# Optimization experiments

Measured on AMD Instinct MI355X. Metric: run time of the kernel, lower is better.

Reference implementation:

```python
import math
import jax, jax.numpy as jnp
from jax import lax

D_MODEL = 1024
BATCH = 32
SEQ = 256
DEPTH = 2
DEC_BATCH = 2
DEC_SEQ = 4096
PAST_LEN = 256

GRID_W = 64
N_GROUPS = 4
GROUP_W = D_MODEL // N_GROUPS
D_MIX = N_GROUPS * GROUP_W
HEAD_DIM = 64
N_HEADS_GROUP = GROUP_W // HEAD_DIM
N_SEGMENTS = 10
W_IN_COLS = N_SEGMENTS * GROUP_W
CONV_K = 31
NA_WIN_R = 8
NA_WIN_C = 16
DIFF_SUB = HEAD_DIM // 2
ROPE_BASE = 10000.0
CHUNK = 128
Q_BLOCK = 128
PEER_HEADS = 8
PEER_NKEYS = 128
PEER_EXPERTS = PEER_NKEYS * PEER_NKEYS
PEER_DKEY = 256
PEER_TOPK = 16
TOKEN_BLOCK = 128
EPS = 1e-6
NEG = -1e30


def rms_norm(x, g):
    xf = x.astype(jnp.float32)
    y = xf * lax.rsqrt(jnp.mean(xf * xf, axis=-1, keepdims=True) + EPS)
    return (y * g.astype(jnp.float32)).astype(x.dtype)


def layer_norm(x, g, b):
    xf = x.astype(jnp.float32)
    mu = jnp.mean(xf, axis=-1, keepdims=True)
    xc = xf - mu
    y = xc * lax.rsqrt(jnp.mean(xc * xc, axis=-1, keepdims=True) + EPS)
    return (y * g.astype(jnp.float32) + b.astype(jnp.float32)).astype(x.dtype)


def adaln(cond, w_mod, b_mod):
    m = jax.nn.silu(cond) @ w_mod + b_mod
    return tuple(jnp.split(m[:, None, :], 6, axis=-1))


def split_heads(x):
    B, L, _ = x.shape
    return x.reshape(B, L, N_HEADS_GROUP, HEAD_DIM).transpose(0, 2, 1, 3)


def merge_heads(x):
    B, H, L, d = x.shape
    return x.transpose(0, 2, 1, 3).reshape(B, L, H * d)


def rope_1d(x, pos):
    half = x.shape[-1] // 2
    inv = ROPE_BASE ** (-jnp.arange(half, dtype=jnp.float32) / half)
    ang = pos[:, None] * inv[None, :]
    cos = jnp.cos(ang).astype(x.dtype)
    sin = jnp.sin(ang).astype(x.dtype)
    x1, x2 = x[..., :half], x[..., half:]
    return jnp.concatenate([x1 * cos - x2 * sin, x1 * sin + x2 * cos], axis=-1)


def axial_rope(x):
    t = jnp.arange(x.shape[-2])
    rows = (t // GRID_W).astype(jnp.float32)
    cols = (t % GRID_W).astype(jnp.float32)
    h = x.shape[-1] // 2
    return jnp.concatenate([rope_1d(x[..., :h], rows), rope_1d(x[..., h:], cols)], axis=-1)


def sweep_queries(fn, *qs):
    B, H, L, _ = qs[0].shape
    nb = L // Q_BLOCK
    blocks = tuple(q.reshape(B, H, nb, Q_BLOCK, q.shape[-1]).transpose(2, 0, 1, 3, 4) for q in qs)
    out = lax.map(lambda qb: fn(*qb), blocks)
    return out.transpose(1, 2, 0, 3, 4).reshape(B, H, L, out.shape[-1])


def softmax_attend(q, k, v):
    scale = q.shape[-1] ** -0.5
    def blk(qb):
        s = jnp.einsum('bhqd,bhkd->bhqk', qb, k).astype(jnp.float32) * scale
        p = jax.nn.softmax(s, axis=-1)
        return jnp.einsum('bhqk,bhkd->bhqd', p.astype(v.dtype), v)
    return sweep_queries(blk, q)


def diff_attend(q1, q2, k1, k2, v, lam):
    scale = DIFF_SUB ** -0.5
    def blk(q1b, q2b):
        s1 = jnp.einsum('bhqd,bhkd->bhqk', q1b, k1).astype(jnp.float32) * scale
        s2 = jnp.einsum('bhqd,bhkd->bhqk', q2b, k2).astype(jnp.float32) * scale
        a = jax.nn.softmax(s1, axis=-1) - lam * jax.nn.softmax(s2, axis=-1)
        return jnp.einsum('bhqk,bhkd->bhqd', a.astype(v.dtype), v)
    return sweep_queries(blk, q1, q2)


def neighbourhood_attend(q, k, v, ck, cv, rel_bias):
    B, H, S, d = q.shape
    rows = S // GRID_W
    wr = min(NA_WIN_R, rows)
    r = jnp.arange(rows)
    r0 = jnp.clip(r - wr // 2, 0, rows - wr)
    row_idx = r0[:, None] + jnp.arange(wr)[None, :]
    dr = row_idx - r[:, None]
    c = jnp.arange(GRID_W)
    c0 = jnp.clip(c - NA_WIN_C // 2, 0, GRID_W - NA_WIN_C)
    in_win = (c[None, :] >= c0[:, None]) & (c[None, :] < c0[:, None] + NA_WIN_C)
    dc_idx = jnp.clip(c[None, :] - c[:, None] + NA_WIN_C - 1, 0, 2 * NA_WIN_C - 2)
    rb = rel_bias[:, dr + NA_WIN_R - 1]
    bias = jnp.take(rb, dc_idx, axis=-1).transpose(0, 1, 3, 2, 4)
    qg = q.reshape(B, H, rows, GRID_W, d)
    kg = k.reshape(B, H, rows, GRID_W, d)[:, :, row_idx]
    vg = v.reshape(B, H, rows, GRID_W, d)[:, :, row_idx]
    scale = d ** -0.5
    s_loc = jnp.einsum('bhrqd,bhrwkd->bhrqwk', qg, kg).astype(jnp.float32) * scale + bias[None].astype(jnp.float32)
    s_loc = jnp.where(in_win[:, None, :], s_loc, NEG)
    s_ctx = jnp.einsum('bhrqd,bhmd->bhrqm', qg, ck).astype(jnp.float32) * scale
    n_loc = wr * GRID_W
    s = jnp.concatenate([s_loc.reshape(B, H, rows, GRID_W, n_loc), s_ctx], axis=-1)
    p = jax.nn.softmax(s, axis=-1).astype(v.dtype)
    p_loc = p[..., :n_loc].reshape(B, H, rows, GRID_W, wr, GRID_W)
    o = (jnp.einsum('bhrqwk,bhrwkd->bhrqd', p_loc, vg)
         + jnp.einsum('bhrqm,bhmd->bhrqd', p[..., n_loc:], cv))
    return o.reshape(B, H, S, d)


def conv_module(a, gate, w, b, ln_g, ln_b):
    y = a * jax.nn.sigmoid(gate)
    y = lax.conv_general_dilated(y, w[:, None, :], window_strides=(1,), padding='SAME',
                                 dimension_numbers=('NWC', 'WIO', 'NWC'),
                                 feature_group_count=GROUP_W) + b
    return jax.nn.silu(layer_norm(y, ln_g, ln_b))


def chunk_gmlp(u, v, ln_g, ln_b, ws, bs):
    u = jax.nn.gelu(u)
    v = layer_norm(jax.nn.gelu(v), ln_g, ln_b)
    B, L, _ = v.shape
    vg = v.reshape(B, L // CHUNK, CHUNK, N_HEADS_GROUP, GROUP_W // N_HEADS_GROUP)
    s = jnp.einsum('gij,bnjgc->bnigc', ws, vg) + bs.T[None, None, :, :, None]
    return u * s.reshape(B, L, GROUP_W)


def peer_ffn(h, wq, sub_keys, pu, pv):
    B, L, D = h.shape
    hb = h.reshape((B * L) // TOKEN_BLOCK, TOKEN_BLOCK, D)
    def blk(xb):
        q = (xb @ wq).reshape(TOKEN_BLOCK, PEER_HEADS, 2, PEER_DKEY // 2)
        s = jnp.einsum('thpk,pnk->thpn', q, sub_keys).astype(jnp.float32)
        sv, si = lax.top_k(s, PEER_TOPK)
        cand_s = (sv[:, :, 0, :, None] + sv[:, :, 1, None, :]).reshape(TOKEN_BLOCK, PEER_HEADS, PEER_TOPK * PEER_TOPK)
        cand_i = (si[:, :, 0, :, None] * PEER_NKEYS + si[:, :, 1, None, :]).reshape(TOKEN_BLOCK, PEER_HEADS, PEER_TOPK * PEER_TOPK)
        top_s, pos = lax.top_k(cand_s, PEER_TOPK)
        eidx = jnp.take_along_axis(cand_i, pos, axis=-1)
        g = jax.nn.softmax(top_s, axis=-1)
        a = jnp.einsum('thkd,td->thk', pu[eidx], xb)
        w = (jax.nn.gelu(a.astype(jnp.float32)) * g).astype(xb.dtype)
        return jnp.einsum('thk,thkd->td', w, pv[eidx])
    return lax.map(blk, hb).reshape(B, L, D)


def trunk_layer(x, mod, p, lam_init, ctx_kv=None):
    latent = ctx_kv is not None
    B, L, _ = x.shape
    sh1, sc1, g1, sh2, sc2, g2 = mod
    h = rms_norm(x, p['norm1']) * (1 + sc1) + sh1
    parts = jnp.split(h @ p['w_in'], N_SEGMENTS, axis=-1)
    conv_o = conv_module(parts[0], parts[1], p['conv_w'], p['conv_b'], p['conv_ln_g'], p['conv_ln_b'])
    nq = rms_norm(split_heads(parts[2]), p['na_qn'])
    nk = rms_norm(split_heads(parts[3]), p['na_kn'])
    nv = split_heads(parts[4])
    if latent:
        na_o = neighbourhood_attend(nq, nk, nv, ctx_kv[0], ctx_kv[1], p['na_bias'])
    else:
        na_o = softmax_attend(nq, nk, nv)
    sub = (B, N_HEADS_GROUP, L, 2, DIFF_SUB)
    dq = rms_norm(split_heads(parts[5]).reshape(sub), p['diff_qn'])
    dk = rms_norm(split_heads(parts[6]).reshape(sub), p['diff_kn'])
    dv = split_heads(parts[7])
    dq1, dq2, dk1, dk2 = dq[..., 0, :], dq[..., 1, :], dk[..., 0, :], dk[..., 1, :]
    if latent:
        ck, cv = ctx_kv[2], ctx_kv[3]
        dq1, dq2 = axial_rope(dq1), axial_rope(dq2)
        dk1 = jnp.concatenate([axial_rope(dk1), ck[..., :DIFF_SUB]], axis=2)
        dk2 = jnp.concatenate([axial_rope(dk2), ck[..., DIFF_SUB:]], axis=2)
        dvals = jnp.concatenate([dv, cv], axis=2)
    else:
        dvals = dv
    dl = p['diff_lambda'].astype(jnp.float32)
    lam = jnp.exp(jnp.sum(dl[0] * dl[1])) - jnp.exp(jnp.sum(dl[2] * dl[3])) + lam_init
    diff_o = diff_attend(dq1, dq2, dk1, dk2, dvals, lam)
    diff_o = rms_norm(diff_o, p['diff_subln']) * (1.0 - lam_init)
    gm_o = chunk_gmlp(parts[8], parts[9], p['gmlp_ln_g'], p['gmlp_ln_b'], p['gmlp_ws'], p['gmlp_bs'])
    mixed = jnp.concatenate([conv_o, merge_heads(na_o), merge_heads(diff_o), gm_o], axis=-1) @ p['w_out']
    x = x + g1 * mixed
    h2 = rms_norm(x, p['norm2']) * (1 + sc2) + sh2
    x = x + g2 * peer_ffn(h2, p['peer_wq'], p['peer_sub_keys'], p['peer_u'], p['peer_v'])
    if latent:
        return x, None
    dk_flat = dk.reshape(B, N_HEADS_GROUP, L, HEAD_DIM)
    return x, (jnp.stack([nk, nv], axis=1), jnp.stack([dk_flat, dv], axis=1))


def setup_inputs(seed: int = 0) -> dict:
    key = jax.random.key(seed)
    ks = iter(jax.random.split(key, 40))
    def nrm(shape, s):
        return jax.random.normal(next(ks), shape, jnp.float32) * s
    cache_shape = (DEC_BATCH, DEPTH, 2, N_HEADS_GROUP, PAST_LEN, HEAD_DIM)
    return {
        'x_prompt': nrm((BATCH, SEQ, D_MODEL), 1.0),
        'x_sample': nrm((DEC_BATCH, DEC_SEQ, D_MODEL), 1.0),
        'cache_na_kv': nrm(cache_shape, 1.0),
        'cache_diff_kv': nrm(cache_shape, 1.0),
        'c': nrm((DEC_BATCH, D_MODEL), 1.0),
        'c_ctx': nrm((D_MODEL,), 1.0),
        'w_mod': nrm((DEPTH, D_MODEL, 6 * D_MODEL), 0.5 * D_MODEL ** -0.5),
        'b_mod': nrm((DEPTH, 6 * D_MODEL), 0.02),
        'norm1_g': 1.0 + nrm((DEPTH, D_MODEL), 0.1),
        'norm2_g': 1.0 + nrm((DEPTH, D_MODEL), 0.1),
        'w_in': nrm((DEPTH, D_MODEL, W_IN_COLS), D_MODEL ** -0.5),
        'conv_w': nrm((DEPTH, CONV_K, GROUP_W), CONV_K ** -0.5),
        'conv_b': nrm((DEPTH, GROUP_W), 0.02),
        'conv_ln_g': 1.0 + nrm((DEPTH, GROUP_W), 0.1),
        'conv_ln_b': nrm((DEPTH, GROUP_W), 0.02),
        'na_qn_g': 1.0 + nrm((DEPTH, HEAD_DIM), 0.1),
        'na_kn_g': 1.0 + nrm((DEPTH, HEAD_DIM), 0.1),
        'na_rel_bias': nrm((DEPTH, N_HEADS_GROUP, 2 * NA_WIN_R - 1, 2 * NA_WIN_C - 1), 0.1),
        'diff_qn_g': 1.0 + nrm((DEPTH, DIFF_SUB), 0.1),
        'diff_kn_g': 1.0 + nrm((DEPTH, DIFF_SUB), 0.1),
        'diff_lambda': nrm((DEPTH, 4, DIFF_SUB), 0.1),
# ... rest of the reference not shown
```

## Files before the change

kernel.hip:

```cpp
#include <hip/hip_runtime.h>
#include <hip/hip_cooperative_groups.h>
#include <cstdio>
namespace cg = cooperative_groups;

#define DI __device__ __forceinline__
typedef unsigned short u16;
typedef unsigned int u32;
using bf16x8 = __attribute__((ext_vector_type(8))) short;
using f32x16 = __attribute__((ext_vector_type(16))) float;
using u32x4 = __attribute__((ext_vector_type(4))) unsigned;
using u32x2 = __attribute__((ext_vector_type(2))) unsigned;
#define MFMA32(a, b, c) __builtin_amdgcn_mfma_f32_32x32x16_bf16((a), (b), (c), 0, 0, 0)

#ifndef PROBE_EPI4
#define PROBE_EPI4 1
#endif
#ifndef PROBE_EPI2
#define PROBE_EPI2 1
#endif
#ifndef EXTRA_SYNCS
#define EXTRA_SYNCS 0
#endif
#ifndef DUP_PHASE
#define DUP_PHASE -1
// ... 49 lines not shown
constexpr size_t OFF_WQB = OFF_BAR + 16384;
constexpr size_t WS_END = OFF_WQB + 8388608;

constexpr size_t OUT_NAKV = 16777216;
constexpr size_t OUT_DKV = 25165824;

struct Params {
  const float* in[31];
  float* out;
  unsigned char* ws;
};

DI int tid_opaque() { int t = threadIdx.x; asm volatile("" : "+v"(t)); return t; }
typedef __bf16 bf16x2_t __attribute__((ext_vector_type(2)));
typedef float f32x2_t __attribute__((ext_vector_type(2)));
DI u32 f2bf(float x) { u32 u = __float_as_uint(x); u += 0x7fffu + ((u >> 16) & 1u); return u >> 16; }
DI u32 pack2(float a, float b) { f32x2_t v = {a, b}; return __builtin_bit_cast(u32, __builtin_convertvector(v, bf16x2_t)); }
DI float bf_lo(u32 p) { return __uint_as_float(p << 16); }
DI float bf_hi(u32 p) { return __uint_as_float(p & 0xffff0000u); }
DI float bf1(u16 v) { return __uint_as_float(((u32)v) << 16); }
DI float sigmoid_f(float x) { return __builtin_amdgcn_rcpf(1.f + __expf(-x)); }
DI float gelu_f(float x) {
  float u = 0.7978845608028654f * (x + 0.044715f * x * x * x);
  float e = __expf(2.f * u);
  float t = 1.f - 2.f * __builtin_amdgcn_rcpf(e + 1.f);
  return 0.5f * x * (1.f + t);
}
DI int crow(int i, int h) { return (i & 3) + 8 * (i >> 2) + 4 * h; }
DI int clampi(int v, int lo, int hi) { return v < lo ? lo : (v > hi ? hi : v); }
DI void st8(u16* dst, const float* v) {
  u32x4 o; o[0] = pack2(v[0], v[1]); o[1] = pack2(v[2], v[3]); o[2] = pack2(v[4], v[5]); o[3] = pack2(v[6], v[7]);
  *(u32x4*)dst = o;
}
DI float swz_xor(float v, int d) {
  int r;
  if (d == 1) r = __builtin_amdgcn_ds_swizzle(__float_as_int(v), (1 << 10) | 0x1F);
  else if (d == 2) r = __builtin_amdgcn_ds_swizzle(__float_as_int(v), (2 << 10) | 0x1F);
  else if (d == 4) r = __builtin_amdgcn_ds_swizzle(__float_as_int(v), (4 << 10) | 0x1F);
  else if (d == 8) r = __builtin_amdgcn_ds_swizzle(__float_as_int(v), (8 << 10) | 0x1F);
  else r = __builtin_amdgcn_ds_swizzle(__float_as_int(v), (16 << 10) | 0x1F);
  return __int_as_float(r);
}
DI float wave_sum(float v) {
#pragma unroll
  for (int d = 32; d >= 1; d >>= 1) v += __shfl_xor(v, d);
  return v;
}
DI const float* xin_row(const Params& p, int l, int t) {
  if (l == 0) return t < TP ? p.in[0] + (size_t)t * 1024 : p.in[1] + (size_t)(t - TP) * 1024;
  return p.out + (size_t)t * 1024;
}
DI int mod_row(int t) { return t < TP ? 0 : 1 + ((t - TP) >> 12); }
template <typename Tp> DI Tp* wsp(const Params& p, size_t off) { return (Tp*)(p.ws + off); }

DI void transpose_tile(const float* src, u16* dst, int K, int N, int k0, int n0, float* t) {
  const int tid = tid_opaque();
#pragma unroll
  for (int i = 0; i < 16; ++i) {
    int k = i * 4 + (tid >> 6), n = tid & 63;
    t[k * 65 + n] = src[(size_t)(k0 + k) * N + n0 + n];
  }
  __syncthreads();
  {
    int n = tid >> 2, kq = (tid & 3) * 16;
    float v[16];
#pragma unroll
    for (int j = 0; j < 16; ++j) v[j] = t[(kq + j) * 65 + n];
    u16* d = dst + (size_t)(n0 + n) * K + k0 + kq;
    st8(d, v); st8(d + 8, v + 8);
  }
  __syncthreads();
}

DI void convert_range(const float* src, u16* dst, size_t n8) {
  size_t stride = (size_t)gridDim.x * 256;
  const int tid_ = tid_opaque();
  for (size_t i = (size_t)blockIdx.x * 256 + tid_; i < n8; i += stride) {
    float4 a = ((const float4*)src)[2 * i], b = ((const float4*)src)[2 * i + 1];
    u32x4 o; o[0] = pack2(a.x, a.y); o[1] = pack2(a.z, a.w); o[2] = pack2(b.x, b.y); o[3] = pack2(b.z, b.w);
    ((u32x4*)dst)[i] = o;
  }
}

DI void quant_rows64(const float* src, unsigned char* dst, float* rscale, int row0) {
  const int tid_ = tid_opaque();
  const int lane = tid_ & 63;
  const int nrows = row0 + 64, nw = 1;
#pragma nounroll
  for (int rb = row0 + (tid_ >> 6) * 16; rb < row0 + (tid_ >> 6) * 16 + 16; rb += 2) {
    float4 v[2][4];
    float am[2];
#pragma unroll
    for (int u = 0; u < 2; ++u) {
      const int row = rb + u * nw;
      const float* s = src + (size_t)(row < nrows ? row : rb) * 1024 + lane * 16;
      float a = 0.f;
#pragma unroll
      for (int i = 0; i < 4; ++i) {
        v[u][i] = *(const float4*)(s + i * 4);
        a = fmaxf(a, fmaxf(fmaxf(fabsf(v[u][i].x), fabsf(v[u][i].y)), fmaxf(fabsf(v[u][i].z), fabsf(v[u][i].w))));
      }
      am[u] = a;
    }
#pragma unroll
    for (int u = 0; u < 2; ++u) {
#pragma unroll
      for (int d = 32; d >= 1; d >>= 1) am[u] = fmaxf(am[u], __shfl_xor(am[u], d));
    }
#pragma unroll
    for (int u = 0; u < 2; ++u) {
      const int row = rb + u * nw;
      if (row < nrows) {
        const float sc = am[u] > 0.f ? 6.f / am[u] : 0.f;
        u32x2 o;
#pragma unroll
        for (int hh = 0; hh < 2; ++hh) {
          u32 pk = 0u;
          pk = __builtin_amdgcn_cvt_scalef32_pk_fp4_f32(pk, v[u][2 * hh].x * sc, v[u][2 * hh].y * sc, 1.0f, 0);
          pk = __builtin_amdgcn_cvt_scalef32_pk_fp4_f32(pk, v[u][2 * hh].z * sc, v[u][2 * hh].w * sc, 1.0f, 1);
          pk = __builtin_amdgcn_cvt_scalef32_pk_fp4_f32(pk, v[u][2 * hh + 1].x * sc, v[u][2 * hh + 1].y * sc, 1.0f, 2);
          pk = __builtin_amdgcn_cvt_scalef32_pk_fp4_f32(pk, v[u][2 * hh + 1].z * sc, v[u][2 * hh + 1].w * sc, 1.0f, 3);
          o[hh] = pk;
        }
        *(u32x2*)(dst + (size_t)row * 512 + lane * 8) = o;
        if (lane == 0) rscale[row] = am[u] * (1.f / 6.f);
      }
    }
  }
}

DI void transpose_item(const Params& p, int item, float* sf) {
  const float* src; u16* dst; int N, it;
  if (item < 1280) { it = item; N = 2560; src = p.in[10]; dst = wsp<u16>(p, OFF_WTIN); }
  else if (item < 1792) { it = item - 1280; N = 1024; src = p.in[26]; dst = wsp<u16>(p, OFF_WTOUT); }
  else { it = item - 1792; N = 2048; src = p.in[27]; dst = wsp<u16>(p, OFF_WTQ); }
  int per_layer = 16 * (N / 64);
  int l = it / per_layer, r = it % per_layer;
  int kt = r / (N / 64), nt = r % (N / 64);
  transpose_tile(src + (size_t)l * 1024 * N, dst + (size_t)l * 1024 * N, 1024, N, kt * 64, nt * 64, sf);
}

DI void phase0(const Params& p, unsigned char* smem) {
  const int tid = tid_opaque(), bid = blockIdx.x, nb = gridDim.x;
  float* sf = (float*)smem;
  if (bid == 0 && tid < 8) wsp<int>(p, OFF_CTR)[tid] = 0;
  for (int i = tid; i < 3072; i += 256) {
    int r = i >> 10, k = i & 1023;
    float c = (r == 0) ? p.in[5][k] : p.in[4][(r - 1) * 1024 + k];
    sf[i] = c * sigmoid_f(c);
  }
  __syncthreads();
  for (int item = bid; item < 384; item += nb) {
    const int l = item / 192, n0 = (item % 192) * 32, col = tid & 31, kg = tid >> 5;
    float a0 = 0.f, a1 = 0.f, a2 = 0.f;
    const float* wm = p.in[6] + (size_t)l * 1024 * 6144 + n0 + col;
    for (int k0 = kg * 128; k0 < kg * 128 + 128; k0 += 16) {
      float w[16];
#pragma unroll
      for (int j = 0; j < 16; ++j) w[j] = wm[(size_t)(k0 + j) * 6144];
#pragma unroll
      for (int j = 0; j < 16; ++j) { a0 += sf[k0 + j] * w[j]; a1 += sf[1024 + k0 + j] * w[j]; a2 += sf[2048 + k0 + j] * w[j]; }
    }
    float* red = sf + 3072;
    red[(kg * 3 + 0) * 32 + col] = a0; red[(kg * 3 + 1) * 32 + col] = a1; red[(kg * 3 + 2) * 32 + col] = a2;
    __syncthreads();
    if (tid < 96) {
      int r = tid >> 5, c = tid & 31;
      float s = 0.f;
#pragma unroll
      for (int g = 0; g < 8; ++g) s += red[(g * 3 + r) * 32 + c];
      wsp<float>(p, OFF_MOD)[(size_t)(l * 3 + r) * 6144 + n0 + c] = s + p.in[7][l * 6144 + n0 + c];
    }
    __syncthreads();
  }
  __syncthreads();
  for (int item = bid; item < 640; item += nb) transpose_item(p, item, sf);
  convert_range(p.in[27], wsp<u16>(p, OFF_WQB), (size_t)2 * 1024 * 2048 / 8);
  convert_range(p.in[28], wsp<u16>(p, OFF_SUBK), (size_t)2 * 2 * 128 * 128 / 8);
  convert_range(p.in[24], wsp<u16>(p, OFF_GWS), (size_t)2 * 4 * 128 * 128 / 8);
  {
    size_t stride = (size_t)nb * 256;
    for (size_t i = (size_t)bid * 256 + tid; i < 262144; i += stride) {
      int d = i & 63, m = (i >> 6) & 255, bl_h = (int)(i >> 14);
      int blv = bl_h >> 2, hh = bl_h & 3;
      size_t sk = ((((size_t)blv * 2 + 0) * 4 + hh) * 256 + m) * 64 + d;
      size_t sv = ((((size_t)blv * 2 + 1) * 4 + hh) * 256 + m) * 64 + d;
      size_t dv = ((size_t)bl_h * 64 + d) * 256 + m;
      wsp<u16>(p, OFF_CKNA)[i] = (u16)f2bf(p.in[2][sk]);
      wsp<u16>(p, OFF_CVNA)[dv] = (u16)f2bf(p.in[2][sv]);
      wsp<u16>(p, OFF_CKD)[i] = (u16)f2bf(p.in[3][sk]);
      wsp<u16>(p, OFF_CVD)[dv] = (u16)f2bf(p.in[3][sv]);
    }
  }
  if (bid == (nb > 1 ? 1 : 0)) {
    for (int i = tid; i < 512; i += 256) {
      int pos = i >> 3, k = i & 7;
      const float invs[8] = {1.0f, 0.31622776601683794f, 0.1f, 0.031622776601683794f, 0.01f, 0.0031622776601683794f, 0.001f, 0.00031622776601683794f};
      float inv = invs[0];
#pragma unroll
      for (int q = 1; q < 8; ++q) inv = (k == q) ? invs[q] : inv;
      float ang = (float)pos * inv;
      float rev = ang * 0.15915494309189535f;
      rev = rev - floorf(rev);
      wsp<float>(p, OFF_ROPE)[i * 2 + 0] = __builtin_amdgcn_cosf(rev);
      wsp<float>(p, OFF_ROPE)[i * 2 + 1] = __builtin_amdgcn_sinf(rev);
    }
  }
}
// ... 570 lines not shown
    const u16* rowp = gv + (size_t)(t0 + tid) * 256;
    float s = 0.f;
    for (int q = 0; q < 32; ++q) {
      u32x4 v = *(const u32x4*)(rowp + q * 8);
#pragma unroll
      for (int j = 0; j < 4; ++j) s += bf_lo(v[j]) + bf_hi(v[j]);
    }
    float mu = s * (1.f / 256.f);
    float vs = 0.f;
    for (int q = 0; q < 32; ++q) {
      u32x4 v = *(const u32x4*)(rowp + q * 8);
#pragma unroll
      for (int j = 0; j < 4; ++j) { float a = bf_lo(v[j]) - mu, bq = bf_hi(v[j]) - mu; vs += a * a + bq * bq; }
    }
    smu[tid] = mu; srs[tid] = rsqrtf(vs * (1.f / 256.f) + EPS);
  }
  __syncthreads();
  {
    const int j = tid & 127, chalf = tid >> 7;
    const float mu = smu[j], rs = srs[j];
    const u16* rowp = gv + (size_t)(t0 + j) * 256 + g * 64 + chalf * 32;
    const float* lg = p.in[22] + l * 256 + g * 64 + chalf * 32;
    const float* lb = p.in[23] + l * 256 + g * 64 + chalf * 32;
#pragma unroll
    for (int q = 0; q < 4; ++q) {
      u32x4 v = *(const u32x4*)(rowp + q * 8);
#pragma unroll
      for (int jj = 0; jj < 4; ++jj) {
        int c0 = q * 8 + jj * 2;
        float a = (bf_lo(v[jj]) - mu) * rs * lg[c0] + lb[c0];
        float bq = (bf_hi(v[jj]) - mu) * rs * lg[c0 + 1] + lb[c0 + 1];
        vnT[(chalf * 32 + c0) * 136 + j] = (u16)f2bf(a);
        vnT[(chalf * 32 + c0 + 1) * 136 + j] = (u16)f2bf(bq);
      }
    }
  }
  __syncthreads();
  f32x16 acc[2];
#pragma unroll
  for (int nt = 0; nt < 2; ++nt)
#pragma unroll
    for (int i = 0; i < 16; ++i) acc[nt][i] = 0.f;
  const u16* wsg = wsp<u16>(p, OFF_GWS) + ((size_t)(l * 4 + g) * 128 + w * 32 + r) * 128;
#pragma unroll
  for (int ks = 0; ks < 8; ++ks) {
    bf16x8 a = *(const bf16x8*)(wsg + ks * 16 + 8 * h);
#pragma unroll
    for (int nt = 0; nt < 2; ++nt) {
      bf16x8 bq = *(const bf16x8*)(vnT + (nt * 32 + r) * 136 + ks * 16 + 8 * h);
      acc[nt] = MFMA32(a, bq, acc[nt]);
    }
  }
  const float* bs = p.in[25] + (size_t)(l * 4 + g) * 128;
  u16* mix = wsp<u16>(p, OFF_MIX);
#pragma unroll
  for (int nt = 0; nt < 2; ++nt)
#pragma unroll
    for (int i = 0; i < 16; ++i) {
      int ir = w * 32 + crow(i, h), cc = nt * 32 + r;
      float u = bf1(gu[(size_t)(t0 + ir) * 256 + g * 64 + cc]);
      mix[(size_t)(t0 + ir) * 1024 + 768 + g * 64 + cc] = (u16)f2bf(u * (acc[nt][i] + bs[ir]));
    }
  __syncthreads();
}

DI void phase_mix(const Params& p, int l, unsigned char* smem, int rep = 0) {
  int* ctr = wsp<int>(p, OFF_CTR) + l + 2 * rep;
  int* sitem = (int*)(smem + SMEM_BYTES - 16);
  while (true) {
    __syncthreads();
    if (threadIdx.x == 0) *sitem = atomicAdd(ctr, 1);
    __syncthreads();
    const int item = *sitem;
    __syncthreads();
    if (item >= (l == 0 ? 3104 : 2560)) break;
    if (item < 256) { if (MIXMASK & 1) attn_item<3>(p, l, item, smem); }
    else if (item < 512) { if (MIXMASK & 2) attn_item<1>(p, l, item - 256, smem); }
    else if (item < 768) { if (MIXMASK & 4) attn_item<2>(p, l, item - 512, smem); }
    else if (item < 1024) { if (MIXMASK & 8) attn_item<0>(p, l, item - 768, smem); }
    else if (item < 1536) { if (MIXMASK & 16) gmlp_item(p, l, item - 1024, smem); }
    else if (item < 2048) { if (MIXMASK & 32) conv_item(p, l, item - 1536, smem); }
    else if (item < 2560) {
      const int q = item - 2048, tab = q >> 8, row0 = l * 16384 + (q & 255) * 64;
      quant_rows64(p.in[tab == 0 ? 29 : 30], p.ws + (tab == 0 ? OFF_PU : OFF_PV), wsp<float>(p, tab == 0 ? OFF_SU : OFF_SV), row0);
    } else if (item < 2816) {
      fusedwq_item(p, item - 2560, smem);
    } else {
#pragma nounroll
      for (int j = 0; j < 4; ++j) {
        const int tt = (item - 2816) * 4 + j;
        const int ti = tt < 512 ? 1280 + tt : 640 + (tt - 512);
        transpose_item(p, ti, (float*)smem);
      }
    }
  }
}

DI void phase_outproj(const Params& p, int l, unsigned char* smem) {
  const int tid = tid_opaque(), lane = tid & 63, w = tid >> 6, r = lane & 31, h = lane >> 5;
  const int wm = w >> 1, wn = w & 1;
  const u16* A = wsp<u16>(p, OFF_MIX);
  const u16* Bt = wsp<u16>(p, OFF_WTOUT) + (size_t)l * 1024 * 1024;
  float* xmid = wsp<float>(p, OFF_XMID);
  GemmPre pre;
  gemm_prefetch(tid, A, Bt, 1024, ((int)blockIdx.x >> 3) * 128, ((int)blockIdx.x & 7) * 128, pre);
  for (int tile = blockIdx.x; tile < 128 * 8; tile += gridDim.x) {
    int mt_ = tile >> 3, nt_ = tile & 7;
    const int m0 = mt_ * 128, n0 = nt_ * 128;
    f32x16 acc[2][2];
    gemm_main<true>(tid, A, Bt, 1024, m0, n0, (u16*)smem, acc, 0, 0, &pre);
    { const int nx = tile + gridDim.x; if (nx < 128 * 8) gemm_prefetch(tid, A, Bt, 1024, (nx >> 3) * 128, (nx & 7) * 128, pre); }
    const float* g1 = wsp<float>(p, OFF_MOD) + (size_t)(l * 3 + mod_row(m0)) * 6144 + 2048;
    acc_to_lds<132>(tid, acc, (float*)smem);
    __syncthreads();
    {
      const float* Ct = (const float*)smem;
      const int c = (tid & 31) * 4;
      const float4 gv = *(const float4*)(g1 + n0 + c);
#pragma unroll
      for (int it = 0; it < 16; ++it) {
        const int row = it * 8 + (tid >> 5), m = m0 + row;
        const float4 cv = *(const float4*)(Ct + row * 132 + c);
        const float4 xv = *(const float4*)(xin_row(p, l, m) + n0 + c);
        *(float4*)(xmid + (size_t)m * 1024 + n0 + c) = make_float4(xv.x + gv.x * cv.x, xv.y + gv.y * cv.y, xv.z + gv.z * cv.z, xv.w + gv.w * cv.w);
      }
    }
  }
}

DI void ins16(float (&Lst)[16], float key) {
#pragma unroll
  for (int j = 15; j >= 1; --j) Lst[j] = __builtin_amdgcn_fmed3f(key, Lst[j - 1], Lst[j]);
  Lst[0] = fmaxf(key, Lst[0]);
}

DI void phase_peerq(const Params& p, int l, unsigned char* smem) {
  const int tid = tid_opaque(), lane = tid & 63, w = tid >> 6, r = lane & 31, h = lane >> 5;
  const int wm = w >> 1, wn = w & 1;
  const u16* A = wsp<u16>(p, OFF_H);
  const u16* Bt = wsp<u16>(p, OFF_WTQ) + (size_t)l * 2048 * 1024;
  u16* sQ = (u16*)smem;
  u16* sS = sQ + 128 * 136;
  float* Ct = (float*)smem;
  u32* tmpl = (u32*)(smem + 66048);
  float* ltmp = wsp<float>(p, OFF_LTMP) + (size_t)blockIdx.x * 4096;
  GemmPre pre;
  gemm_prefetch(tid, A, Bt, 1024, ((int)blockIdx.x >> 3) * 128, (((int)blockIdx.x & 7) * 2) * 128, pre);
  for (int item = blockIdx.x; item < 1024; item += gridDim.x) {
    const int m0 = (item >> 3) * 128, hd = item & 7;
#pragma nounroll
    for (int pp = 0; pp < 2; ++pp) {
      f32x16 acc[2][2];
      gemm_main<true>(tid, A, Bt, 1024, m0, (hd * 2 + pp) * 128, (u16*)smem, acc, 0, 0, &pre);
      {
        const int nitem = pp == 0 ? item : item + (int)gridDim.x, npp = pp ^ 1;
        if (nitem < 1024) gemm_prefetch(tid, A, Bt, 1024, (nitem >> 3) * 128, ((nitem & 7) * 2 + npp) * 128, pre);
      }
      acc_to_lds(tid, acc, Ct);
      __syncthreads();
      const int row = tid & 127, half = tid >> 7;
      float Lc[16];
#pragma unroll
      for (int j = 0; j < 16; ++j) Lc[j] = -INFINITY;
#pragma nounroll
      for (int j0 = 0; j0 < 64; j0 += 8) {
#pragma unroll
        for (int jj = 0; jj < 8; ++jj) {
// ... 42 lines not shown
          }
        }
      }
      float ev[16]; int ei[16];
      float mx = 0.f, den = 0.f;
#pragma unroll
      for (int k = 0; k < 16; ++k) {
        u32 code = __float_as_uint(Tl[k]) & 255u;
        u32 ka = lists[(row * 2 + 0) * 16 + (code >> 4)];
        u32 kb = lists[(row * 2 + 1) * 16 + (code & 15u)];
        float s = __uint_as_float(ka & 0xffffff80u) + __uint_as_float(kb & 0xffffff80u);
        if (k == 0) mx = s;
        float e = __expf(s - mx);
        ev[k] = e; den += e;
        ei[k] = (int)((ka & 127u) * 128u + (kb & 127u));
      }
      const float rden = 1.f / den;
      int* eo = wsp<int>(p, OFF_EIDX) + ((size_t)(m0 + row) * 8 + hd) * 16;
      float* go = wsp<float>(p, OFF_GATE) + ((size_t)(m0 + row) * 8 + hd) * 16;
#pragma unroll
      for (int k = 0; k < 16; k += 4) {
        *(int4*)(eo + k) = make_int4(ei[k], ei[k + 1], ei[k + 2], ei[k + 3]);
        *(float4*)(go + k) = make_float4(ev[k] * rden, ev[k + 1] * rden, ev[k + 2] * rden, ev[k + 3] * rden);
      }
    }
  }
}

typedef float f32x2 __attribute__((ext_vector_type(2)));
typedef _Float16 h2_t __attribute__((ext_vector_type(2)));
DI float dot16f4h(const u32x2& a, const h2_t (&hh)[8]) {
  float s = 0.f;
  s = __builtin_amdgcn_fdot2(__builtin_amdgcn_cvt_scalef32_pk_f16_fp4(a[0], 1.0f, 0), hh[0], s, false);
  s = __builtin_amdgcn_fdot2(__builtin_amdgcn_cvt_scalef32_pk_f16_fp4(a[0], 1.0f, 1), hh[1], s, false);
  s = __builtin_amdgcn_fdot2(__builtin_amdgcn_cvt_scalef32_pk_f16_fp4(a[0], 1.0f, 2), hh[2], s, false);
  s = __builtin_amdgcn_fdot2(__builtin_amdgcn_cvt_scalef32_pk_f16_fp4(a[0], 1.0f, 3), hh[3], s, false);
  s = __builtin_amdgcn_fdot2(__builtin_amdgcn_cvt_scalef32_pk_f16_fp4(a[1], 1.0f, 0), hh[4], s, false);
  s = __builtin_amdgcn_fdot2(__builtin_amdgcn_cvt_scalef32_pk_f16_fp4(a[1], 1.0f, 1), hh[5], s, false);
  s = __builtin_amdgcn_fdot2(__builtin_amdgcn_cvt_scalef32_pk_f16_fp4(a[1], 1.0f, 2), hh[6], s, false);
  s = __builtin_amdgcn_fdot2(__builtin_amdgcn_cvt_scalef32_pk_f16_fp4(a[1], 1.0f, 3), hh[7], s, false);
  return s;
}
DI float dot16f4(const u32x2& a, const float (&hf)[16]) {
  f32x2 s = {0.f, 0.f};
#pragma unroll
  for (int q = 0; q < 2; ++q) {
#pragma unroll
    for (int b = 0; b < 4; ++b) {
      f32x2 e;
      if (b == 0) e = __builtin_amdgcn_cvt_scalef32_pk_f32_fp4(a[q], 1.0f, 0);
      else if (b == 1) e = __builtin_amdgcn_cvt_scalef32_pk_f32_fp4(a[q], 1.0f, 1);
      else if (b == 2) e = __builtin_amdgcn_cvt_scalef32_pk_f32_fp4(a[q], 1.0f, 2);
      else e = __builtin_amdgcn_cvt_scalef32_pk_f32_fp4(a[q], 1.0f, 3);
      f32x2 hv = {hf[8 * q + 2 * b], hf[8 * q + 2 * b + 1]};
      s = __builtin_elementwise_fma(e, hv, s);
    }
  }
  return s[0] + s[1];
}

DI void phase_peer(const Params& p, int l, unsigned char* smem) {
  const int tid = tid_opaque(), lane = tid & 63, w = tid >> 6;
  const int gw = blockIdx.x * 4 + w, nw = gridDim.x * 4;
  const unsigned char* PU = p.ws + OFF_PU + (size_t)l * 16384 * 512;
  const unsigned char* PV = p.ws + OFF_PV + (size_t)l * 16384 * 512;
  const float* SU = wsp<float>(p, OFF_SU) + l * 16384;
  const float* SV = wsp<float>(p, OFF_SV) + l * 16384;
  u16* H = wsp<u16>(p, OFF_H);
  const int* EI = wsp<int>(p, OFF_EIDX);
  const float* GT = wsp<float>(p, OFF_GATE);
  const float* xmid = wsp<float>(p, OFF_XMID);
  float* wbuf = (float*)smem + w * 1024;
  const __amdgpu_buffer_rsrc_t rsU = __builtin_amdgcn_make_buffer_rsrc((void*)PU, (short)0, 16384 * 512, 0x00020000);
  const __amdgpu_buffer_rsrc_t rsV = __builtin_amdgcn_make_buffer_rsrc((void*)PV, (short)0, 16384 * 512, 0x00020000);
  const unsigned loff8 = (unsigned)lane * 8u;
  const bool b0 = lane & 1, b1 = lane & 2, b2 = lane & 4, b3 = lane & 8, b4 = lane & 16;
  const int l31 = lane & 31;
#pragma nounroll
  for (int tb = gw; tb < T; tb += nw * 8) {
#pragma nounroll
    for (int i = 0; i < 8; ++i) {
      const int t = tb + i * nw;
      if (t >= T) break;
      h2_t hf[8];
      {
        u32x4 ha = *(const u32x4*)(H + (size_t)t * 1024 + lane * 16);
        u32x4 hb = *(const u32x4*)(H + (size_t)t * 1024 + lane * 16 + 8);
#pragma unroll
        for (int q = 0; q < 4; ++q) {
          h2_t x = {(_Float16)bf_lo(ha[q]), (_Float16)bf_hi(ha[q])}; hf[q] = x;
          h2_t y = {(_Float16)bf_lo(hb[q]), (_Float16)bf_hi(hb[q])}; hf[4 + q] = y;
        }
      }
      int e8[8];
#pragma unroll
      for (int hd = 0; hd < 8; ++hd) e8[hd] = EI[(size_t)t * 128 + hd * 16 + (lane & 15)];
      u32x2 ruA[16], ruB[16];
#define P1_LOAD(R, HD) { _Pragma("unroll") for (int k = 0; k < 16; ++k) { const int ek = __builtin_amdgcn_readlane(e8[HD], k); R[k] = __builtin_bit_cast(u32x2, __builtin_amdgcn_raw_buffer_load_b64(rsU, (int)loff8, ek * 512, 0)); } }
#define P1_COMP(R, HD) { \
        const float g = GT[(size_t)t * 128 + (HD) * 16 + (lane & 15)]; \
        const float su = SU[e8[HD]], sv = SV[e8[HD]]; \
        float part[16]; \
        _Pragma("unroll") for (int k = 0; k < 16; ++k) part[k] = dot16f4h(R[k], hf); \
        float q8[8], q4[4], q2[2], q1; \
        _Pragma("unroll") for (int j = 0; j < 8; ++j) { float keep = b0 ? part[2 * j + 1] : part[2 * j]; float send = b0 ? part[2 * j] : part[2 * j + 1]; q8[j] = keep + swz_xor(send, 1); } \
        _Pragma("unroll") for (int j = 0; j < 4; ++j) { float keep = b1 ? q8[2 * j + 1] : q8[2 * j]; float send = b1 ? q8[2 * j] : q8[2 * j + 1]; q4[j] = keep + swz_xor(send, 2); } \
        _Pragma("unroll") for (int j = 0; j < 2; ++j) { float keep = b2 ? q4[2 * j + 1] : q4[2 * j]; float send = b2 ? q4[2 * j] : q4[2 * j + 1]; q2[j] = keep + swz_xor(send, 4); } \
        { float keep = b3 ? q2[1] : q2[0]; float send = b3 ? q2[0] : q2[1]; q1 = keep + swz_xor(send, 8); } \
        q1 += swz_xor(q1, 16); \
        q1 += __shfl_xor(q1, 32); \
        const float wgt = gelu_f(q1 * su) * g * sv; \
        if (lane < 16) wbuf[i * 128 + (HD) * 16 + lane] = wgt; }
      P1_LOAD(ruA, 0)
#pragma unroll
      for (int hd = 0; hd < 8; hd += 2) {
        P1_LOAD(ruB, hd + 1)
        P1_COMP(ruA, hd)
        if (hd + 2 < 8) P1_LOAD(ruA, hd + 2)
        P1_COMP(ruB, hd + 1)
      }
#undef P1_LOAD
#undef P1_COMP
    }
#pragma nounroll
    for (int i = 0; i < 8; ++i) {
      const int t = tb + i * nw;
      if (t >= T) break;
      float acc[16];
#pragma unroll
      for (int j = 0; j < 16; ++j) acc[j] = 0.f;
      int e8[8];
#pragma unroll
      for (int hd = 0; hd < 8; ++hd) e8[hd] = EI[(size_t)t * 128 + hd * 16 + (lane & 15)];
      u32x2 rvA[16], rvB[16];
#define P2_LOAD(R, HD) { _Pragma("unroll") for (int k = 0; k < 16; ++k) { const int ek = __builtin_amdgcn_readlane(e8[HD], k); R[k] = __builtin_bit_cast(u32x2, __builtin_amdgcn_raw_buffer_load_b64(rsV, (int)loff8, ek * 512, 0)); } }
#define P2_COMP(R, HD) { \
        const float wgt = wbuf[i * 128 + (HD) * 16 + (lane & 15)]; \
        _Pragma("unroll") for (int k = 0; k < 16; ++k) { \
          const float wk = __uint_as_float(__builtin_amdgcn_readlane(__float_as_uint(wgt), k)); \
          _Pragma("unroll") for (int q = 0; q < 2; ++q) { \
            f32x2 e0 = __builtin_amdgcn_cvt_scalef32_pk_f32_fp4(R[k][q], 1.0f, 0); \
            f32x2 e1 = __builtin_amdgcn_cvt_scalef32_pk_f32_fp4(R[k][q], 1.0f, 1); \
            f32x2 e2 = __builtin_amdgcn_cvt_scalef32_pk_f32_fp4(R[k][q], 1.0f, 2); \
            f32x2 e3 = __builtin_amdgcn_cvt_scalef32_pk_f32_fp4(R[k][q], 1.0f, 3); \
            acc[8 * q] += wk * e0[0]; acc[8 * q + 1] += wk * e0[1]; acc[8 * q + 2] += wk * e1[0]; acc[8 * q + 3] += wk * e1[1]; \
            acc[8 * q + 4] += wk * e2[0]; acc[8 * q + 5] += wk * e2[1]; acc[8 * q + 6] += wk * e3[0]; acc[8 * q + 7] += wk * e3[1]; } } }
      P2_LOAD(rvA, 0)
#pragma unroll
      for (int hd = 0; hd < 8; hd += 2) {
        P2_LOAD(rvB, hd + 1)
        P2_COMP(rvA, hd)
        if (hd + 2 < 8) P2_LOAD(rvA, hd + 2)
        P2_COMP(rvB, hd + 1)
      }
#undef P2_LOAD
#undef P2_COMP
      const float* g2 = wsp<float>(p, OFF_MOD) + (size_t)(l * 3 + mod_row(t)) * 6144 + 5120;
      float* yo = p.out + (size_t)t * 1024;
      const float* xm = xmid + (size_t)t * 1024;
      float ss = 0.f;
#pragma unroll
      for (int q = 0; q < 4; ++q) {
        int n = lane * 16 + q * 4;
        float4 x0 = *(const float4*)(xm + n);
        float4 ga = *(const float4*)(g2 + n);
        acc[4 * q] = x0.x + ga.x * acc[4 * q]; acc[4 * q + 1] = x0.y + ga.y * acc[4 * q + 1];
        acc[4 * q + 2] = x0.z + ga.z * acc[4 * q + 2]; acc[4 * q + 3] = x0.w + ga.w * acc[4 * q + 3];
        *(float4*)(yo + n) = make_float4(acc[4 * q], acc[4 * q + 1], acc[4 * q + 2], acc[4 * q + 3]);
        ss += acc[4 * q] * acc[4 * q] + acc[4 * q + 1] * acc[4 * q + 1] + acc[4 * q + 2] * acc[4 * q + 2] + acc[4 * q + 3] * acc[4 * q + 3];
      }
      if (l == 0) {
        ss = wave_sum(ss);
        const float rs = rsqrtf(ss * (1.f / 1024.f) + EPS);
        const float* gam = p.in[8] + 1024;
        const float* md = wsp<float>(p, OFF_MOD) + (size_t)(3 + mod_row(t)) * 6144;
        float hv[16];
#pragma unroll
        for (int q = 0; q < 4; ++q) {
          int n = lane * 16 + q * 4;
          float4 gg = *(const float4*)(gam + n), sh = *(const float4*)(md + n), sc = *(const float4*)(md + 1024 + n);
          hv[4 * q] = acc[4 * q] * rs * gg.x * (1.f + sc.x) + sh.x; hv[4 * q + 1] = acc[4 * q + 1] * rs * gg.y * (1.f + sc.y) + sh.y;
          hv[4 * q + 2] = acc[4 * q + 2] * rs * gg.z * (1.f + sc.z) + sh.z; hv[4 * q + 3] = acc[4 * q + 3] * rs * gg.w * (1.f + sc.w) + sh.w;
        }
        st8(H + (size_t)t * 1024 + lane * 16, hv);
        st8(H + (size_t)t * 1024 + lane * 16 + 8, hv + 8);
      }
    }
  }
}

#define XB_TMO      128
#define XB_XCNT(j)  (256  + 64 * (j))
#define XB_XSUB(j)  (1280 + 64 * (j))
#define XB_XGEN(j)  (2304 + 64 * (j))
#define XB_TOP      3328
#define XB_TOPGEN   3392
#define XCD_BAR_WORDS 3456
#define XB_SPIN_CAP (1u << 20)
#define LAS __attribute__((address_space(3)))
DI unsigned xb_ld(unsigned* p) { return __hip_atomic_load(p, __ATOMIC_RELAXED, __HIP_MEMORY_SCOPE_AGENT); }
DI unsigned xb_add(unsigned* p, unsigned v) { return __hip_atomic_fetch_add(p, v, __ATOMIC_RELAXED, __HIP_MEMORY_SCOPE_AGENT); }
DI unsigned xb_xcc_id() { return (unsigned)__builtin_amdgcn_s_getreg((3 << 11) | 20) & 0xFu; }
#define XB_SPIN(cond, bar) do { unsigned _sp = 0; while (cond) { __builtin_amdgcn_s_sleep(1); \
    if ((++_sp & 255u) == 0u) { if (xb_ld(&(bar)[XB_TMO])) break; if (_sp > XB_SPIN_CAP) { atomicAdd(&(bar)[XB_TMO], 1u); break; } } } } while (0)
struct XcdBarrier { unsigned* bar; unsigned x; volatile LAS unsigned* st; };
DI XcdBarrier xcd_barrier_post(unsigned* bar, volatile LAS unsigned* st) {
  XcdBarrier b; b.bar = bar; b.x = xb_xcc_id(); b.st = st;
  if (threadIdx.x == 0) (void)xb_add(&bar[XB_XCNT(b.x)], 1u);
  return b;
}
DI void xcd_barrier_complete(unsigned* bar, unsigned x, unsigned& nloc, unsigned& nx) {
  const unsigned G = gridDim.x * gridDim.y * gridDim.z;
  unsigned sum, cnt, mine, sp = 0u;
  for (;;) {
    sum = 0u; cnt = 0u; mine = 0u;
#pragma unroll
    for (unsigned j = 0; j < 16; ++j) { const unsigned c = xb_ld(&bar[XB_XCNT(j)]); sum += c; cnt += (c > 0u) ? 1u : 0u; mine = (j == x) ? c : mine; }
    if (sum == G) break;
    __builtin_amdgcn_s_sleep(1);
    if ((++sp & 255u) == 0u) { if (xb_ld(&bar[XB_TMO])) break; if (sp > XB_SPIN_CAP) { atomicAdd(&bar[XB_TMO], 1u); break; } }
  }
  nloc = mine > 0u ? mine : 1u; nx = cnt > 0u ? cnt : 1u;
}
DI void xcd_barrier(const XcdBarrier& b) {
  asm volatile("s_waitcnt vmcnt(0)" ::: "memory");
  __syncthreads();
  if (threadIdx.x == 0) {
    unsigned* bar = b.bar;
    __builtin_amdgcn_s_waitcnt(0);
    unsigned nloc = b.st[0], nx = b.st[1];
    if (nloc == 0u) { xcd_barrier_complete(bar, b.x, nloc, nx); b.st[0] = nloc; b.st[1] = nx; }
    const unsigned old = xb_add(&bar[XB_XSUB(b.x)], 1u);
    const unsigned gen = old / nloc;
    if (old + 1u == (gen + 1u) * nloc) {
      __builtin_amdgcn_fence(__ATOMIC_RELEASE, "agent");
      asm volatile("s_waitcnt vmcnt(0)" ::: "memory");
// ... 79 lines not shown
```

Baseline: 1.810 ms.

## Quantize PEER U table to int4 and use integer sdot8 for expert scoring

The PEER down-projection table U is now quantized to symmetric int4 (scale 7) instead of FP4. The hidden activation is quantized per token to about 8 bits, split into high and low int4 nibbles, and the expert dot products run on sdot8 integer instructions instead of converting FP4 and doing half-precision dots. The V-table phase also drops its double-buffered register loads in favour of a single buffer, which lowers register pressure but gives up load/compute overlap. The activation quantization adds rounding error and a cross-lane max reduction per token.

```diff
diff --git a/kernel.hip b/kernel.hip
--- a/kernel.hip
+++ b/kernel.hip
@@ -155,7 +155,7 @@
   }
 }
 
-DI void quant_rows64(const float* src, unsigned char* dst, float* rscale, int row0) {
+DI void quant_rows64(const float* src, unsigned char* dst, float* rscale, int row0, const bool as_int4) {
   const int tid_ = tid_opaque();
   const int lane = tid_ & 63;
   const int nrows = row0 + 64, nw = 1;
@@ -184,8 +184,18 @@
     for (int u = 0; u < 2; ++u) {
       const int row = rb + u * nw;
       if (row < nrows) {
-        const float sc = am[u] > 0.f ? 6.f / am[u] : 0.f;
+        const float sc = am[u] > 0.f ? (as_int4 ? 7.f : 6.f) / am[u] : 0.f;
         u32x2 o;
+        if (as_int4) {
+#pragma unroll
+          for (int hh = 0; hh < 2; ++hh) {
+            const float f[8] = {v[u][2 * hh].x, v[u][2 * hh].y, v[u][2 * hh].z, v[u][2 * hh].w, v[u][2 * hh + 1].x, v[u][2 * hh + 1].y, v[u][2 * hh + 1].z, v[u][2 * hh + 1].w};
+            u32 pk = 0u;
+#pragma unroll
+            for (int i = 0; i < 8; ++i) { int q = (int)__builtin_rintf(f[i] * sc); q = q < -7 ? -7 : (q > 7 ? 7 : q); pk |= ((u32)q & 0xFu) << (4 * i); }
+            o[hh] = pk;
+          }
+        } else
 #pragma unroll
         for (int hh = 0; hh < 2; ++hh) {
           u32 pk = 0u;
@@ -196,7 +206,7 @@
           o[hh] = pk;
         }
         *(u32x2*)(dst + (size_t)row * 512 + lane * 8) = o;
-        if (lane == 0) rscale[row] = am[u] * (1.f / 6.f);
+        if (lane == 0) rscale[row] = am[u] * (as_int4 ? (1.f / 7.f) : (1.f / 6.f));
       }
     }
   }
@@ -933,7 +943,7 @@
     else if (item < 2048) { if (MIXMASK & 32) conv_item(p, l, item - 1536, smem); }
     else if (item < 2560) {
       const int q = item - 2048, tab = q >> 8, row0 = l * 16384 + (q & 255) * 64;
-      quant_rows64(p.in[tab == 0 ? 29 : 30], p.ws + (tab == 0 ? OFF_PU : OFF_PV), wsp<float>(p, tab == 0 ? OFF_SU : OFF_SV), row0);
+      quant_rows64(p.in[tab == 0 ? 29 : 30], p.ws + (tab == 0 ? OFF_PU : OFF_PV), wsp<float>(p, tab == 0 ? OFF_SU : OFF_SV), row0, tab == 0);
     } else if (item < 2816) {
       fusedwq_item(p, item - 2560, smem);
     } else {
@@ -1142,14 +1152,31 @@
     for (int i = 0; i < 8; ++i) {
       const int t = tb + i * nw;
       if (t >= T) break;
-      h2_t hf[8];
+      int hiW[2], loW[2];
+      float inv_hs;
       {
         u32x4 ha = *(const u32x4*)(H + (size_t)t * 1024 + lane * 16);
         u32x4 hb = *(const u32x4*)(H + (size_t)t * 1024 + lane * 16 + 8);
-#pragma unroll
-        for (int q = 0; q < 4; ++q) {
-          h2_t x = {(_Float16)bf_lo(ha[q]), (_Float16)bf_hi(ha[q])}; hf[q] = x;
-          h2_t y = {(_Float16)bf_lo(hb[q]), (_Float16)bf_hi(hb[q])}; hf[4 + q] = y;
+        float hv[16];
+#pragma unroll
+        for (int q = 0; q < 4; ++q) { hv[2 * q] = bf_lo(ha[q]); hv[2 * q + 1] = bf_hi(ha[q]); hv[8 + 2 * q] = bf_lo(hb[q]); hv[8 + 2 * q + 1] = bf_hi(hb[q]); }
+        float hm = 0.f;
+#pragma unroll
+        for (int j = 0; j < 16; ++j) hm = fmaxf(hm, fabsf(hv[j]));
+#pragma unroll
+        for (int d = 32; d >= 1; d >>= 1) hm = fmaxf(hm, __shfl_xor(hm, d));
+        const float hs = hm > 0.f ? 119.f / hm : 0.f;
+        inv_hs = hm * (1.f / 119.f);
+#pragma unroll
+        for (int w2 = 0; w2 < 2; ++w2) {
+          u32 ph = 0u, pl = 0u;
+#pragma unroll
+          for (int i = 0; i < 8; ++i) {
+            const int hq = (int)__builtin_rintf(hv[8 * w2 + i] * hs);
+            const int hi = (hq + 8) >> 4, lo = hq - 16 * hi;
+            ph |= ((u32)hi & 0xFu) << (4 * i); pl |= ((u32)lo & 0xFu) << (4 * i);
+          }
+          hiW[w2] = (int)ph; loW[w2] = (int)pl;
         }
       }
       int e8[8];
@@ -1161,7 +1188,10 @@
         const float g = GT[(size_t)t * 128 + (HD) * 16 + (lane & 15)]; \
         const float su = SU[e8[HD]], sv = SV[e8[HD]]; \
         float part[16]; \
-        _Pragma("unroll") for (int k = 0; k < 16; ++k) part[k] = dot16f4h(R[k], hf); \
+        _Pragma("unroll") for (int k = 0; k < 16; ++k) { \
+          int dh = __builtin_amdgcn_sdot8((int)R[k][0], hiW[0], 0, false); dh = __builtin_amdgcn_sdot8((int)R[k][1], hiW[1], dh, false); \
+          int dl = __builtin_amdgcn_sdot8((int)R[k][0], loW[0], 0, false); dl = __builtin_amdgcn_sdot8((int)R[k][1], loW[1], dl, false); \
+          part[k] = (float)(16 * dh + dl); } \
         float q8[8], q4[4], q2[2], q1; \
         _Pragma("unroll") for (int j = 0; j < 8; ++j) { float keep = b0 ? part[2 * j + 1] : part[2 * j]; float send = b0 ? part[2 * j] : part[2 * j + 1]; q8[j] = keep + swz_xor(send, 1); } \
         _Pragma("unroll") for (int j = 0; j < 4; ++j) { float keep = b1 ? q8[2 * j + 1] : q8[2 * j]; float send = b1 ? q8[2 * j] : q8[2 * j + 1]; q4[j] = keep + swz_xor(send, 2); } \
@@ -1169,7 +1199,7 @@
         { float keep = b3 ? q2[1] : q2[0]; float send = b3 ? q2[0] : q2[1]; q1 = keep + swz_xor(send, 8); } \
         q1 += swz_xor(q1, 16); \
         q1 += __shfl_xor(q1, 32); \
-        const float wgt = gelu_f(q1 * su) * g * sv; \
+        const float wgt = gelu_f(q1 * su * inv_hs) * g * sv; \
         if (lane < 16) wbuf[i * 128 + (HD) * 16 + lane] = wgt; }
       P1_LOAD(ruA, 0)
 #pragma unroll
@@ -1192,7 +1222,7 @@
       int e8[8];
 #pragma unroll
       for (int hd = 0; hd < 8; ++hd) e8[hd] = EI[(size_t)t * 128 + hd * 16 + (lane & 15)];
-      u32x2 rvA[16], rvB[16];
+      u32x2 rvA[16];
 #define P2_LOAD(R, HD) { _Pragma("unroll") for (int k = 0; k < 16; ++k) { const int ek = __builtin_amdgcn_readlane(e8[HD], k); R[k] = __builtin_bit_cast(u32x2, __builtin_amdgcn_raw_buffer_load_b64(rsV, (int)loff8, ek * 512, 0)); } }
 #define P2_COMP(R, HD) { \
         const float wgt = wbuf[i * 128 + (HD) * 16 + (lane & 15)]; \
@@ -1205,13 +1235,10 @@
             f32x2 e3 = __builtin_amdgcn_cvt_scalef32_pk_f32_fp4(R[k][q], 1.0f, 3); \
             acc[8 * q] += wk * e0[0]; acc[8 * q + 1] += wk * e0[1]; acc[8 * q + 2] += wk * e1[0]; acc[8 * q + 3] += wk * e1[1]; \
             acc[8 * q + 4] += wk * e2[0]; acc[8 * q + 5] += wk * e2[1]; acc[8 * q + 6] += wk * e3[0]; acc[8 * q + 7] += wk * e3[1]; } } }
-      P2_LOAD(rvA, 0)
-#pragma unroll
-      for (int hd = 0; hd < 8; hd += 2) {
-        P2_LOAD(rvB, hd + 1)
+#pragma unroll
+      for (int hd = 0; hd < 8; ++hd) {
+        P2_LOAD(rvA, hd)
         P2_COMP(rvA, hd)
-        if (hd + 2 < 8) P2_LOAD(rvA, hd + 2)
-        P2_COMP(rvB, hd + 1)
       }
 #undef P2_LOAD
 #undef P2_COMP
```

Measured after the change: 1.759 ms. 1.03x faster.
